# Optimization experiments

Measured on AMD Instinct MI355X. Metric: run time of the kernel, lower is better.

## Reference

```python
import jax, jax.numpy as jnp
from jax import lax

D_MODEL = 1024
BATCH = 8
SEQ = 2048
DEPTH = 2

MIX_WIDTH = D_MODEL // 2
N_BRANCH = 3
A_HEAD_DIM = 64
A_HEADS = MIX_WIDTH // A_HEAD_DIM
A_WIDTH = A_HEADS * A_HEAD_DIM
A_RANK_W = 64
A_RANK_A = 64
A_RANK_G = 128
A_GN_EPS = 64e-5
B_KEY_DIM = 128
B_VAL_DIM = 128
B_HEADS = MIX_WIDTH // B_VAL_DIM
B_WIDTH = B_HEADS * B_VAL_DIM
B_CHUNK = 64
C_HEAD_DIM = 64
C_HEADS = MIX_WIDTH // C_HEAD_DIM
C_KV_HEADS = 2
C_WIDTH = C_HEADS * C_HEAD_DIM
IDX_HEADS = 4
IDX_DIM = C_HEAD_DIM
TOPK_MAX = 256
Q_BLOCK = 128
ROPE_THETA = 10000.0
D_FF = 2816
CONV_WIDTH = 3
NORM_EPS = 1e-6

A_COLS = 3 * A_WIDTH + A_RANK_W + A_RANK_A + A_RANK_G
B_COLS = 4 * B_WIDTH
C_COLS = C_WIDTH + 2 * C_KV_HEADS * C_HEAD_DIM + IDX_HEADS * IDX_DIM + IDX_DIM + IDX_HEADS
GATE_COLS = N_BRANCH * D_MODEL
IN_COLS = A_COLS + B_COLS + C_COLS + GATE_COLS


F32 = jnp.float32


def _split(t, sizes):
    out, start = [], 0
    for s in sizes:
        out.append(t[..., start:start + s])
        start += s
    return out


def rms_norm(x, g):
    xf = x.astype(F32)
    y = xf * lax.rsqrt(jnp.mean(xf * xf, axis=-1, keepdims=True) + NORM_EPS)
    return (y * g.astype(F32)).astype(x.dtype)


def token_shift(p):
    return jnp.pad(p, ((0, 0), (1, 0), (0, 0)))[:, :-1]


def rope_tables(seq, dim):
    half = dim // 2
    inv_freq = ROPE_THETA ** (-jnp.arange(half, dtype=F32) * (2.0 / dim))
    ang = jnp.arange(seq, dtype=F32)[:, None] * inv_freq[None, :]
    return jnp.cos(ang), jnp.sin(ang)


def apply_rope(t, cos, sin):
    half = t.shape[-1] // 2
    tf = t.astype(F32)
    t1, t2 = tf[..., :half], tf[..., half:]
    c, s = cos[None, :, None, :], sin[None, :, None, :]
    return jnp.concatenate([t1 * c - t2 * s, t2 * c + t1 * s], axis=-1).astype(t.dtype)


def rwkv7_scan(r, w, k, v, a, b):
    bsz, _, heads, n = r.shape

    def step(state, inp):
        r_t, w_t, k_t, v_t, a_t, b_t = inp
        sa = jnp.einsum('bhij,bhj->bhi', state, a_t)
        state = (state * w_t[:, :, None, :] + sa[..., None] * b_t[:, :, None, :]
                 + v_t[..., None] * k_t[:, :, None, :])
        return state, jnp.einsum('bhij,bhj->bhi', state, r_t)

    xs = tuple(jnp.moveaxis(t, 1, 0) for t in (r, w, k, v, a, b))
    _, ys = lax.scan(step, jnp.zeros((bsz, heads, n, n), F32), xs)
    return jnp.moveaxis(ys, 0, 1)


def rwkv7_branch(p, mu, w0, w_up, a0, a_up, g_up, k_k, k_a, r_k, gn_g, gn_b):
    bsz, seq, _ = p.shape
    p = p + (token_shift(p) - p) * mu
    r, k, v, wd, ad, gd = _split(p, (A_WIDTH, A_WIDTH, A_WIDTH, A_RANK_W, A_RANK_A, A_RANK_G))
    w_log = -jax.nn.softplus(-(w0 + jnp.tanh(wd) @ w_up).astype(F32)) - 0.5
    decay = jnp.exp(-jnp.exp(w_log))
    a = jax.nn.sigmoid((a0 + ad @ a_up).astype(F32))
    g = jax.nn.sigmoid(gd) @ g_up

    def hd(t):
        return t.astype(F32).reshape(bsz, seq, A_HEADS, A_HEAD_DIM)

    kk = hd(k * k_k)
    kk = kk * lax.rsqrt(jnp.maximum(jnp.sum(kk * kk, axis=-1, keepdims=True), 1e-24))
    k_mod = hd(k.astype(F32) * (1.0 + (a - 1.0) * k_a.astype(F32)))
    r_h, v_h, a_h = hd(r), hd(v), hd(a)
    y = rwkv7_scan(r_h, hd(decay), k_mod, v_h, -kk, kk * a_h)
    mean = jnp.mean(y, axis=-1, keepdims=True)
    var = jnp.mean(jnp.square(y - mean), axis=-1, keepdims=True)
    y = ((y - mean) * lax.rsqrt(var + A_GN_EPS)).reshape(bsz, seq, A_WIDTH)
    y = y * gn_g.astype(F32) + gn_b.astype(F32)
    bonus = jnp.sum(r_h * k_mod * r_k.astype(F32), axis=-1, keepdims=True) * v_h
    y = y + bonus.reshape(bsz, seq, A_WIDTH)
    return (y * g.astype(F32)).astype(p.dtype)


def hgrn2_chunk_step(state, inp):
    q, k, g, v = inp
    b = jnp.cumsum(g, axis=2)
    causal = jnp.tril(jnp.ones((B_CHUNK, B_CHUNK), dtype=bool))
    diff = b[:, :, :, None, :] - b[:, :, None, :, :]
    decay = jnp.exp(jnp.where(causal[:, :, None], diff, -jnp.inf))
    scores = jnp.einsum('bhtd,bhsd,bhtsd->bhts', q, k, decay)
    o = (jnp.einsum('bhts,bhsv->bhtv', scores, v)
         + jnp.einsum('bhtd,bhdv->bhtv', q * jnp.exp(b), state))
    b_end = b[:, :, -1:, :]
    state = (state * jnp.exp(b_end)[:, :, 0, :, None]
             + jnp.einsum('bhsd,bhsv->bhdv', k * jnp.exp(b_end - b), v))
    return state, o


def hgrn2_branch(p, lb, gn_g):
    bsz, seq, _ = p.shape
    q, f, i, g = _split(p, (B_WIDTH, B_WIDTH, B_WIDTH, B_WIDTH))
    f = f.astype(F32)
    lb = lb.astype(F32)
    log_f = jnp.logaddexp(jnp.log(lb), jnp.log1p(-lb) + jax.nn.log_sigmoid(f))
    k_in = (1.0 - lb) * jax.nn.sigmoid(-f)
    n_chunk = seq // B_CHUNK

    def chunks(t, d):
        return t.astype(F32).reshape(bsz, n_chunk, B_CHUNK, B_HEADS, d).transpose(1, 0, 3, 2, 4)

    s0 = jnp.zeros((bsz, B_HEADS, B_KEY_DIM, B_VAL_DIM), F32)
    _, o = lax.scan(hgrn2_chunk_step, s0,
                    (chunks(q, B_KEY_DIM), chunks(k_in, B_KEY_DIM),
                     chunks(log_f, B_KEY_DIM), chunks(i, B_VAL_DIM)))
    o = o.transpose(1, 0, 3, 2, 4).reshape(bsz, seq, B_HEADS, B_VAL_DIM)
    o = o * lax.rsqrt(jnp.mean(o * o, axis=-1, keepdims=True) + NORM_EPS)
    o = o.reshape(bsz, seq, B_WIDTH) * gn_g.astype(F32) * jax.nn.silu(g.astype(F32))
    return o.astype(p.dtype)


def dsa_branch(p, cos, sin):
    bsz, seq, _ = p.shape
    kv_w = C_KV_HEADS * C_HEAD_DIM
    q, k, v, qi, ki, wi = _split(p, (C_WIDTH, kv_w, kv_w, IDX_HEADS * IDX_DIM, IDX_DIM, IDX_HEADS))
    q = apply_rope(q.reshape(bsz, seq, C_HEADS, C_HEAD_DIM), cos, sin)
    k = apply_rope(k.reshape(bsz, seq, C_KV_HEADS, C_HEAD_DIM), cos, sin)
    v = v.reshape(bsz, seq, C_KV_HEADS, C_HEAD_DIM)
    qi = apply_rope(qi.reshape(bsz, seq, IDX_HEADS, IDX_DIM), cos, sin)
    ki = apply_rope(ki[:, :, None, :], cos, sin)[:, :, 0, :].astype(F32)
    wi = wi.astype(F32) * (IDX_HEADS ** -0.5) * (IDX_DIM ** -0.5)
    n_blk = seq // Q_BLOCK
    k_sel = min(TOPK_MAX, seq // 4)
    group = C_HEADS // C_KV_HEADS
    s_pos = jnp.arange(seq)

    def blockify(t):
        return jnp.moveaxis(t.reshape(bsz, n_blk, Q_BLOCK, *t.shape[2:]), 1, 0)

    def attend(args):
        qb, qib, wib, t0 = args
        t_pos = t0 + jnp.arange(Q_BLOCK)
        causal = s_pos[None, :] <= t_pos[:, None]
        dots = jnp.einsum('bqhd,bsd->bqhs', qib.astype(F32), ki)
        score = jnp.einsum('bqhs,bqh->bqs', jax.nn.relu(dots), wib)
        score = jnp.where(causal[None], score, -jnp.inf)
        _, idx = lax.top_k(score, k_sel)
        kg = jax.vmap(lambda kb, ib: kb[ib])(k, idx)
        vg = jax.vmap(lambda vb, ib: vb[ib])(v, idx)
        valid = idx <= t_pos[None, :, None]
        qg = qb.reshape(bsz, Q_BLOCK, C_KV_HEADS, group, C_HEAD_DIM)
        logits = jnp.einsum('bqcgd,bqkcd->bqcgk', qg, kg).astype(F32) * (C_HEAD_DIM ** -0.5)
        logits = jnp.where(valid[:, :, None, None, :], logits, -jnp.inf)
        prob = jax.nn.softmax(logits, axis=-1).astype(vg.dtype)
        out = jnp.einsum('bqcgk,bqkcd->bqcgd', prob, vg)
        return out.reshape(bsz, Q_BLOCK, C_WIDTH)

    outs = lax.map(attend, (blockify(q), blockify(qi), blockify(wi),
                            jnp.arange(n_blk, dtype=jnp.int32) * Q_BLOCK))
    return jnp.moveaxis(outs, 0, 1).reshape(bsz, seq, C_WIDTH).astype(p.dtype)


def conv_glu(h, w_up, conv_w, conv_b, w_down):
    seq = h.shape[1]
    up = h @ w_up
    up_pad = jnp.pad(up, ((0, 0), (CONV_WIDTH - 1, 0), (0, 0)))
    c = conv_b
    for j in range(CONV_WIDTH):
        c = c + conv_w[j] * up_pad[:, j:j + seq]
    gate, val = _split(c, (D_FF, D_FF))
    return (jax.nn.silu(gate) * val) @ w_down


def setup_inputs(seed: int = 0) -> dict:
    key = jax.random.key(seed)
    ks = iter(jax.random.split(key, 32))

    def nrm(shape, scale):
        return jax.random.normal(next(ks), shape, F32) * scale

    def uni(shape, lo, hi):
        return jax.random.uniform(next(ks), shape, F32, lo, hi)

    f2 = 2 * D_FF
    return {
        'x': nrm((BATCH, SEQ, D_MODEL), 1.0),
        'norm_mix_g': 1.0 + nrm((DEPTH, D_MODEL), 0.02),
        'w_in': nrm((DEPTH, D_MODEL, IN_COLS), D_MODEL ** -0.5),
        'a_mu': uni((DEPTH, A_COLS), 0.0, 1.0),
        'a_w0': uni((DEPTH, A_WIDTH), -5.0, 0.0),
        'a_w_up': nrm((DEPTH, A_RANK_W, A_WIDTH), 0.5 * A_RANK_W ** -0.5),
        'a_a0': nrm((DEPTH, A_WIDTH), 0.5),
        'a_a_up': nrm((DEPTH, A_RANK_A, A_WIDTH), 0.5 * A_RANK_A ** -0.5),
        'a_g_up': nrm((DEPTH, A_RANK_G, A_WIDTH), A_RANK_G ** -0.5),
        'a_k_k': 0.85 + nrm((DEPTH, A_WIDTH), 0.05),
        'a_k_a': 1.0 + nrm((DEPTH, A_WIDTH), 0.05),
        'a_r_k': nrm((DEPTH, A_HEADS, A_HEAD_DIM), 0.1),
        'a_gn_g': 1.0 + nrm((DEPTH, A_WIDTH), 0.02),
        'a_gn_b': nrm((DEPTH, A_WIDTH), 0.02),
        'b_lb_logits': nrm((DEPTH, B_HEADS * B_KEY_DIM), 1.0),
        'b_gn_g': 1.0 + nrm((DEPTH, B_WIDTH), 0.02),
        'w_branch': nrm((DEPTH, N_BRANCH, MIX_WIDTH, D_MODEL), MIX_WIDTH ** -0.5),
        'w_o': nrm((DEPTH, D_MODEL, D_MODEL), D_MODEL ** -0.5),
        'norm_ffn_g': 1.0 + nrm((DEPTH, D_MODEL), 0.02),
        'w_up': nrm((DEPTH, D_MODEL, f2), D_MODEL ** -0.5),
        'conv_w': nrm((DEPTH, CONV_WIDTH, f2), CONV_WIDTH ** -0.5),
        'conv_b': nrm((DEPTH, f2), 0.02),
        'w_down': nrm((DEPTH, D_FF, D_MODEL), D_FF ** -0.5),
        'norm_final_g': 1.0 + nrm((D_MODEL,), 0.02),
    }


def reference(x, norm_mix_g, w_in, a_mu, a_w0, a_w_up, a_a0, a_a_up, a_g_up, a_k_k, a_k_a,
              a_r_k, a_gn_g, a_gn_b, b_lb_logits, b_gn_g, w_branch, w_o, norm_ffn_g,
              w_up, conv_w, conv_b, w_down, norm_final_g):
    bsz, seq, _ = x.shape
    cos, sin = rope_tables(seq, C_HEAD_DIM)
    lb_cum = jnp.cumsum(jax.nn.softmax(b_lb_logits.astype(F32), axis=0), axis=0)
    lower_bounds = lb_cum - lb_cum[0]
    h = x
    for layer in range(DEPTH):
        u = rms_norm(h, norm_mix_g[layer])
        p = u @ w_in[layer]
        p_a, p_b, p_c, p_gate = _split(p, (A_COLS, B_COLS, C_COLS, GATE_COLS))
        y_a = rwkv7_branch(p_a, a_mu[layer], a_w0[layer], a_w_up[layer], a_a0[layer],
                           a_a_up[layer], a_g_up[layer], a_k_k[layer], a_k_a[layer],
                           a_r_k[layer], a_gn_g[layer], a_gn_b[layer])
        y_b = hgrn2_branch(p_b, lower_bounds[layer], b_gn_g[layer])
        y_c = dsa_branch(p_c, cos, sin)
        ys = jnp.stack([y_a, y_b, y_c], axis=2)
        branch = jnp.einsum('bsnc,ncd->bsnd', ys, w_branch[layer])
# ... rest of the reference not shown
```

## Files before the change

kernel.hip:

```cpp
#include <hip/hip_runtime.h>
#include <hip/hip_cooperative_groups.h>
#include <cstdio>
#include <cstdint>
namespace cg = cooperative_groups;

#ifndef PHMASK
#define PHMASK 2047
#endif
#ifndef REPMASK
#define REPMASK 0
#endif
#ifndef PROBE_DOUBLE
#define PROBE_DOUBLE 0
#endif
#ifndef PROBE_SCAN2
#define PROBE_SCAN2 0
#endif
#ifndef TKMASK
#define TKMASK 7
#endif
#ifndef MK_SINGLE
#define MK_SINGLE 1
#endif

// ... 230 lines not shown
                    unsigned long long m0 = 0ull, m1 = 0ull;
                    if (!first) { m0 = __hip_atomic_load(mp, __ATOMIC_RELAXED, __HIP_MEMORY_SCOPE_AGENT); m1 = __hip_atomic_load(mp + 1, __ATOMIC_RELAXED, __HIP_MEMORY_SCOPE_AGENT); }
                    const unsigned ga = (unsigned)g0, gb = (unsigned)(g0 >> 32), gc = (unsigned)g1, gd = (unsigned)(g1 >> 32);
                    const unsigned ma = (unsigned)m0, mb = (unsigned)(m0 >> 32), mc = (unsigned)m1, md = (unsigned)(m1 >> 32);
                    u32x4 w;
                    w.x = cvt_pk_bf16(bflo(ma) + bflo(ga) * v0[0], bfhi(ma) + bfhi(ga) * v0[1]);
                    w.y = cvt_pk_bf16(bflo(mb) + bflo(gb) * v0[2], bfhi(mb) + bfhi(gb) * v0[3]);
                    w.z = cvt_pk_bf16(bflo(mc) + bflo(gc) * v1[0], bfhi(mc) + bfhi(gc) * v1[1]);
                    w.w = cvt_pk_bf16(bflo(md) + bflo(gd) * v1[2], bfhi(md) + bfhi(gd) * v1[3]);
                    *(u32x4*)(rowb + COL_MRG + bj * HALF) = w;
                }
            }
    }
};
struct EpiResid {
    const float* base; float* out;
    __device__ __forceinline__ void operator()(AccT& acc, const Unit& u, int wr, int wc, int fr, int fq) const {
        const int row0 = u.pm * BM + wr * 64 + fr, colb = u.pn * BM + wc * 32 + 8 * fq;
#pragma unroll
        for (int ai = 0; ai < 2; ++ai)
#pragma unroll
            for (int m = 0; m < 4; ++m) {
                const size_t off = (size_t)(row0 + ai * HALF + m * 16) * DM + colb;
#pragma unroll
                for (int bj = 0; bj < 2; ++bj) {
                    const f32x4 b0 = *(const f32x4*)(base + off + bj * HALF), b1 = *(const f32x4*)(base + off + bj * HALF + 4);
                    *(f32x4*)(out + off + bj * HALF) = b0 + acc[ai][bj][m][0];
                    *(f32x4*)(out + off + bj * HALF + 4) = b1 + acc[ai][bj][m][1];
                }
            }
    }
};
struct EpiUp {
    bf16_t* P; float* HALO; const float* cw; const float* cb;
    __device__ __forceinline__ void operator()(AccT& acc, const Unit& u, int wr, int wc, int fr_in, int fq_in) const {
        int fr = fr_in, fq = fq_in;
        asm volatile("" : "+v"(fr), "+v"(fq));
        const int row0 = u.pm * BM + wr * 64 + fr;
        const int jb = u.pn * 128 + wc * 32 + 8 * fq;
#pragma unroll
        for (int ai = 0; ai < 2; ++ai) {
            const int s = u.pm * 4 + ai * 2 + wr;
#pragma unroll
            for (int bj = 0; bj < 2; ++bj)
#pragma unroll
                for (int n = 0; n < 2; ++n) {
                    const int colp = u.pn * BM + bj * HALF + wc * 32 + 8 * fq + 4 * n;
                    if (fr < 2) *(f32x4*)(HALO + (size_t)(s * 4 + fr) * F2 + colp) = acc[ai][bj][0][n];
                    if (fr >= 14) *(f32x4*)(HALO + (size_t)(s * 4 + fr - 12) * F2 + colp) = acc[ai][bj][3][n];
                }
        }
#pragma unroll
        for (int ai = 0; ai < 2; ++ai)
#pragma unroll
            for (int m = 0; m < 4; ++m) {
                const int row = row0 + ai * HALF + m * 16;
#pragma unroll
                for (int n = 0; n < 2; ++n) {
                    f32x4 cv[2];
                    asm volatile("" ::: "memory");
#pragma unroll
                    for (int bj = 0; bj < 2; ++bj) {
                        const int co = bj * DFF + jb + 4 * n;
                        const f32x4 w0 = *(const f32x4*)(cw + co), w1 = *(const f32x4*)(cw + F2 + co), w2 = *(const f32x4*)(cw + 2 * F2 + co), bb = *(const f32x4*)(cb + co);
#pragma unroll
                        for (int e = 0; e < 4; ++e) {
                            const float cur = acc[ai][bj][m][n][e];
                            const float prv = m > 0 ? acc[ai][bj][m > 0 ? m - 1 : 0][n][e] : 0.f;
                            const float a1 = dpp_mov<0x121>(cur), a2 = dpp_mov<0x122>(cur), b1 = dpp_mov<0x121>(prv), b2 = dpp_mov<0x122>(prv);
                            const float p1 = fr >= 1 ? a1 : b1, p2 = fr >= 2 ? a2 : b2;
                            cv[bj][e] = bb[e] + w0[e] * p2 + w1[e] * p1 + w2[e] * cur;
                        }
                        __builtin_amdgcn_sched_barrier(0);
                    }
                    const f32x4 g0 = cv[0], v0 = cv[1];
                    u32x2 w;
                    w.x = cvt_pk_bf16(g0[0] * sigmoidf_(g0[0]) * v0[0], g0[1] * sigmoidf_(g0[1]) * v0[1]);
                    w.y = cvt_pk_bf16(g0[2] * sigmoidf_(g0[2]) * v0[2], g0[3] * sigmoidf_(g0[3]) * v0[3]);
                    if (!(m == 0 && fr < 2)) *(u32x2*)(P + (size_t)row * LDP + COL_ACT + jb + 4 * n) = w;
                    __builtin_amdgcn_sched_barrier(0);
                }
            }
    }
};
}

struct Ctx {
    const float* in[24]; float* out; unsigned char* ws;
    bf16_t* P; bf16_t* VT; float* HALO; float* ROPE;
    bf16_t *Win, *Wg, *Wbr, *Wo, *Wup, *Wdn;
    int tid, lane, wave, G, bid;
};

__device__ __forceinline__ int srccol(int mode, int n) {
    if (mode == 0) return n;
    if (mode == 2) return 4932 + n;
    if (mode == 3) { const int tile = n >> 8, w = n & 255, j = tile * 128 + (w & 127); return (w < 128) ? j : DFF + j; }
    if (n < 3840) return n;
    const int c = n - 3840;
    if (c >= 1092) return -1;
    if (c < 640 || (c >= 768 && c < 1088)) { const int base = c & ~63, i = c & 63; return 3840 + base + (i >> 1) + 32 * (i & 1); }
    return 3840 + c;
}
__device__ __forceinline__ void tr_item(const float* W, int ldw, int K, int N, bf16_t* WT, int mode, int item, LAS float* scr, int lane) {
    const int nblk = N / 32, kb = item / nblk, nb = item % nblk, k0 = 64 * kb, n0 = 32 * nb;
    const int sc = srccol(mode, n0 + (lane & 31));
#pragma unroll 8
    for (int i = 0; i < 32; ++i) { const int kk = 2 * i + (lane >> 5); scr[kk * 33 + (lane & 31)] = (sc >= 0) ? W[(size_t)(k0 + kk) * ldw + sc] : 0.f; }
    asm volatile("s_waitcnt lgkmcnt(0)" ::: "memory");
    const int c = lane & 7;
#pragma unroll
    for (int j = 0; j < 4; ++j) { const int n = (lane >> 3) + 8 * j; const LAS float* s = scr + (8 * c) * 33 + n;
        u32x4 o; o.x = pk2(s[0 * 33], s[1 * 33]); o.y = pk2(s[2 * 33], s[3 * 33]); o.z = pk2(s[4 * 33], s[5 * 33]); o.w = pk2(s[6 * 33], s[7 * 33]);
        *(u32x4*)(WT + (size_t)(n0 + n) * K + k0 + 8 * c) = o; }
    asm volatile("s_waitcnt lgkmcnt(0)" ::: "memory");
}
__device__ __forceinline__ void rms_row(const float* xrow, const float* g, bf16_t* obf, float* of32, int lane) {
    const f32x4* xr = (const f32x4*)xrow + lane; const f32x4* gr = (const f32x4*)g + lane;
    f32x4 v[4]; float s = 0.f;
#pragma unroll
    for (int j = 0; j < 4; ++j) { v[j] = xr[64 * j]; s += (v[j].x * v[j].x + v[j].y * v[j].y) + (v[j].z * v[j].z + v[j].w * v[j].w); }
    const float rs = 1.f / sqrtf(wave_sum(s) * (1.f / DM) + 1e-6f);
#pragma unroll
    for (int j = 0; j < 4; ++j) {
        const f32x4 gg = gr[64 * j]; const f32x4 o = v[j] * rs * gg;
        if (obf) { u32x2 w; w.x = pk2(o.x, o.y); w.y = pk2(o.z, o.w); *((u32x2*)obf + lane + 64 * j) = w; }
        else *((f32x4*)of32 + lane + 64 * j) = o;
    }
}
__device__ __forceinline__ void phase_prep(const Ctx& X, LAS unsigned char* lds, int layer) {
    LAS float* scr = (LAS float*)(lds + X.wave * 8448);
    const int gw = X.bid * 8 + X.wave, NGW = X.G * 8;
    constexpr int I_IN = 16 * 160, I_G = 16 * 96, I_BR = 8 * 32, I_O = 16 * 32, I_UP = 16 * 176, I_DN = 44 * 32;
    constexpr int NITEMS = I_IN + I_G + 3 * I_BR + I_O + I_UP + I_DN;
    const float* w_in = X.in[2] + (size_t)layer * DM * IN_COLS;
    const float* w_br = X.in[16] + (size_t)layer * 3 * 512 * DM;
    const float* w_o = X.in[17] + (size_t)layer * DM * DM;
    const float* w_up = X.in[19] + (size_t)layer * DM * F2;
    const float* w_dn = X.in[22] + (size_t)layer * DFF * DM;
    for (int it = gw; it < NITEMS; it += NGW) {
        int r = it;
        if (r < I_IN) { tr_item(w_in, IN_COLS, DM, 5120, X.Win, 1, r, scr, X.lane); continue; } r -= I_IN;
        if (r < I_G) { tr_item(w_in, IN_COLS, DM, 3072, X.Wg, 2, r, scr, X.lane); continue; } r -= I_G;
        if (r < 3 * I_BR) { const int b = r / I_BR; tr_item(w_br + (size_t)b * 512 * DM, DM, 512, DM, X.Wbr + (size_t)b * DM * 512, 0, r % I_BR, scr, X.lane); continue; } r -= 3 * I_BR;
        if (r < I_O) { tr_item(w_o, DM, DM, DM, X.Wo, 0, r, scr, X.lane); continue; } r -= I_O;
        if (r < I_UP) { tr_item(w_up, F2, DM, F2, X.Wup, 3, r, scr, X.lane); continue; } r -= I_UP;
        tr_item(w_dn, DM, DFF, DM, X.Wdn, 0, r, scr, X.lane);
    }
    const float* h = (layer == 0) ? X.in[0] : X.out;
    const float* g = X.in[1] + (size_t)layer * DM;
    for (int m = gw; m < T_TOK; m += NGW) rms_row(h + (size_t)m * DM, g, X.P + (size_t)m * LDP, nullptr, X.lane);
    if (layer == 0) {
        for (int idx = X.bid * 512 + X.tid; idx < SEQ * 32; idx += X.G * 512) {
            const int t = idx >> 5, p = idx & 31;
            const float inv = exp2f(-(float)p * 0.03125f * 13.287712379549449f);
            const float ang = (float)t * inv;
            const double rev = (double)ang * 0.15915494309189535;
            const float fr = (float)(rev - floor(rev));
            X.ROPE[2 * idx] = __builtin_amdgcn_cosf(fr); X.ROPE[2 * idx + 1] = __builtin_amdgcn_sinf(fr);
        }
    }
}

__device__ __forceinline__ float wave_sum_fast(float x) {
    x = red16(x);
    const float r0 = __builtin_bit_cast(float, __builtin_amdgcn_readlane(__builtin_bit_cast(int, x), 0)), r1 = __builtin_bit_cast(float, __builtin_amdgcn_readlane(__builtin_bit_cast(int, x), 16));
    const float r2 = __builtin_bit_cast(float, __builtin_amdgcn_readlane(__builtin_bit_cast(int, x), 32)), r3 = __builtin_bit_cast(float, __builtin_amdgcn_readlane(__builtin_bit_cast(int, x), 48));
    return (r0 + r1) + (r2 + r3);
}
#define LDS_BAR() do { asm volatile("s_waitcnt lgkmcnt(0)" ::: "memory"); __builtin_amdgcn_s_barrier(); asm volatile("" ::: "memory"); } while (0)
constexpr int RW_TS = 16, RW_NCH = SEQ / RW_TS, RW_BUF = 33280;
__device__ __forceinline__ void phase_rwkv_pre(const Ctx& X, LAS unsigned char* lds, int layer) {
    LAS float* Rr = (LAS float*)(lds);           LAS float* Kk = (LAS float*)(lds + 4096);   LAS float* Vv = (LAS float*)(lds + 8192);
    LAS float* W1 = (LAS float*)(lds + 12288);   LAS float* AS = (LAS float*)(lds + 16384);
    LAS bf16_t* WDb = (LAS bf16_t*)(lds + 20480);
    LAS bf16_t* ADb = (LAS bf16_t*)(lds + 22784);
    LAS bf16_t* WTu = (LAS bf16_t*)(lds + 25088);
    LAS bf16_t* WTa = (LAS bf16_t*)(lds + 34304);
    LAS float* MU = (LAS float*)(lds + 43520);
    const int tid = X.tid, lane = tid & 63, wv = X.wave;
    const float* mu = X.in[3] + layer * 1792;
    const float* w0 = X.in[4] + layer * 512;   const float* w_up = X.in[5] + (size_t)layer * 64 * 512;
    const float* a0 = X.in[6] + layer * 512;   const float* a_up = X.in[7] + (size_t)layer * 64 * 512;
    const float* k_k = X.in[9] + layer * 512;  const float* k_a = X.in[10] + layer * 512;  const float* r_k = X.in[11] + layer * 512;
    const bf16_t* BND = (const bf16_t*)(X.ws + WS_BND);
    float* SCAL = (float*)(X.ws + WS_SCAL);
    const int ln = lane & 15, lg = lane >> 4;
    int last_h = -1;
    float p_kk = 0.f, p_ka = 0.f, p_rk = 0.f, q_w0 = 0.f, q_a0 = 0.f;
    const int c = tid & 63, tg = tid >> 6;
    u32x4 pc4[2], pp4[2]; bool have_pf = false;
    pc4[0] = pc4[1] = pp4[0] = pp4[1] = (u32x4){0u, 0u, 0u, 0u};
#define PRE_LOAD(uu) do { const int h_ = (uu) & 7, tile_ = (uu) >> 3; _Pragma("unroll") for (int it = 0; it < 2; ++it) { const int idx = tid + 512 * it; pc4[it] = (u32x4){0u, 0u, 0u, 0u}; pp4[it] = (u32x4){0u, 0u, 0u, 0u}; \
        if (idx < 16 * 40) { const int tt = idx / 40, vv = idx - tt * 40; \
            const int col = vv < 8 ? h_ * 64 + 8 * vv : (vv < 16 ? 512 + h_ * 64 + 8 * (vv - 8) : (vv < 24 ? 1024 + h_ * 64 + 8 * (vv - 16) : 1536 + 8 * (vv - 24))); \
            const size_t row = (size_t)tile_ * 16 + tt; pc4[it] = *(const u32x4*)(X.P + row * LDP + COL_PA + col); \
            if (tt > 0) pp4[it] = *(const u32x4*)(X.P + (row - 1) * LDP + COL_PA + col); else if ((tile_ & 127) != 0) pp4[it] = *(const u32x4*)(BND + (size_t)(tile_ - 1) * 1792 + col); } } } while (0)
#pragma unroll 1
    for (int u = X.bid; u < 8192; u += X.G) {
        const int h = u & 7, tile = u >> 3, hc = h * 64 + c;
        if (h != last_h) {
            __syncthreads();
            for (int idx = tid; idx < 64 * 64; idx += 512) { const int m = idx >> 6, cc = idx & 63;
                WTu[cc * 72 + m] = (bf16_t)f2bf(w_up[m * 512 + h * 64 + cc]); WTa[cc * 72 + m] = (bf16_t)f2bf(a_up[m * 512 + h * 64 + cc]); }
            if (tid < 320) { const int cc = tid; const int col = cc < 64 ? h * 64 + cc : (cc < 128 ? 512 + h * 64 + cc - 64 : (cc < 192 ? 1024 + h * 64 + cc - 128 : 1536 + cc - 192)); MU[cc] = mu[col]; }
            p_kk = k_k[hc]; p_ka = k_a[hc]; p_rk = r_k[hc];
            q_w0 = w0[h * 64 + 16 * (wv & 3) + ln]; q_a0 = a0[h * 64 + 16 * (wv & 3) + ln];
            last_h = h;
            __syncthreads();
        }
        if (!have_pf) { PRE_LOAD(u); }
#pragma unroll
        for (int it = 0; it < 2; ++it) {
            const int idx = tid + 512 * it;
            if (idx < 16 * 40) {
                const int tt = idx / 40, vv = idx - tt * 40, cc0 = 8 * vv;
                const u32x4 c4 = pc4[it], p4 = pp4[it];
                const f32x4 m0 = *(const LAS f32x4*)&MU[cc0], m1 = *(const LAS f32x4*)&MU[cc0 + 4];
                float cur[8], prv[8], val[8];
                cur[0] = bflo(c4.x); cur[1] = bfhi(c4.x); cur[2] = bflo(c4.y); cur[3] = bfhi(c4.y); cur[4] = bflo(c4.z); cur[5] = bfhi(c4.z); cur[6] = bflo(c4.w); cur[7] = bfhi(c4.w);
                prv[0] = bflo(p4.x); prv[1] = bfhi(p4.x); prv[2] = bflo(p4.y); prv[3] = bfhi(p4.y); prv[4] = bflo(p4.z); prv[5] = bfhi(p4.z); prv[6] = bflo(p4.w); prv[7] = bfhi(p4.w);
#pragma unroll
                for (int e = 0; e < 8; ++e) val[e] = cur[e] + (prv[e] - cur[e]) * (e < 4 ? m0[e & 3] : m1[e & 3]);
                if (vv < 24) {
#pragma unroll
                    for (int e = 0; e < 8; ++e) val[e] = bf2f((bf16_t)f2bf(val[e]));
                    LAS float* dst = (vv < 8 ? Rr : (vv < 16 ? Kk : Vv)) + tt * 64 + 8 * (vv & 7);
                    *(LAS f32x4*)dst = (f32x4){val[0], val[1], val[2], val[3]}; *(LAS f32x4*)(dst + 4) = (f32x4){val[4], val[5], val[6], val[7]};
                } else {
                    const int lr0 = 8 * (vv - 24);
                    LAS bf16_t* dst;
                    if (lr0 < 64) { dst = WDb + tt * 72 + lr0;
#pragma unroll
                        for (int e = 0; e < 8; ++e) { const float ex = __expf(2.f * val[e]); val[e] = 1.f - 2.f / (ex + 1.f); } }
                    else dst = ADb + tt * 72 + lr0 - 64;
                    u32x4 o; o.x = pk2(val[0], val[1]); o.y = pk2(val[2], val[3]); o.z = pk2(val[4], val[5]); o.w = pk2(val[6], val[7]);
                    *(LAS u32x4*)dst = o;
                }
            }
        }
        have_pf = false;
        if (u + X.G < 8192 && ((u + X.G) & 7) == h) { PRE_LOAD(u + X.G); have_pf = true; }
        LDS_BAR();
        if (wv < 4) {
            const int nt = wv, chm = 16 * nt + ln;
            f32x4 cw_ = (f32x4){0.f, 0.f, 0.f, 0.f}, ca_ = cw_;
#pragma unroll
            for (int ks = 0; ks < 2; ++ks) {
                const bf16x8 xa = *(const LAS bf16x8*)&WDb[ln * 72 + ks * 32 + 8 * lg], xb = *(const LAS bf16x8*)&WTu[(16 * nt + ln) * 72 + ks * 32 + 8 * lg];
                cw_ = __builtin_amdgcn_mfma_f32_16x16x32_bf16(xa, xb, cw_, 0, 0, 0);
                const bf16x8 ya = *(const LAS bf16x8*)&ADb[ln * 72 + ks * 32 + 8 * lg], yb = *(const LAS bf16x8*)&WTa[(16 * nt + ln) * 72 + ks * 32 + 8 * lg];
                ca_ = __builtin_amdgcn_mfma_f32_16x16x32_bf16(ya, yb, ca_, 0, 0, 0);
            }
#pragma unroll
            for (int r = 0; r < 4; ++r) {
                const int tt = 4 * lg + r;
                const float z = -(q_w0 + cw_[r]);
                const float sp = fmaxf(z, 0.f) + __logf(1.f + __expf(-fabsf(z)));
                const float e = __expf(-sp - 0.5f);
                W1[tt * 64 + chm] = bf2f((bf16_t)f2bf(-expm1f(-e)));
                AS[tt * 64 + chm] = bf2f((bf16_t)f2bf(sigmoidf_(q_a0 + ca_[r])));
            }
        }
        LDS_BAR();
#pragma unroll
        for (int q = 0; q < 2; ++q) {
            const int tt = 2 * tg + q;
            const size_t row = (size_t)tile * 16 + tt;
            const float w1 = W1[tt * 64 + c], a = AS[tt * 64 + c];
            const float kraw = Kk[tt * 64 + c], r = Rr[tt * 64 + c], v = Vv[tt * 64 + c];
            const float kk0 = kraw * p_kk;
            const float inv = 1.f / sqrtf(fmaxf(wave_sum_fast(kk0 * kk0), 1e-24f));
            const float kk = kk0 * inv;
            const float kmod = kraw * (1.f + (a - 1.f) * p_ka);
            const float bvec = kk * a;
            const float br = wave_sum_fast(bvec * r), kr = wave_sum_fast(kmod * r), bonus = wave_sum_fast(r * kmod * p_rk);
            bf16_t* rp_ = X.P + row * LDP;
            rp_[COL_PA + hc] = (bf16_t)f2bf(r); rp_[COL_PA + 512 + hc] = (bf16_t)f2bf(kraw); rp_[COL_PA + 1024 + hc] = (bf16_t)f2bf(v);
            rp_[hc] = (bf16_t)f2bf(w1); rp_[512 + hc] = (bf16_t)f2bf(a);
            if (c == 0) *(f32x4*)(SCAL + (row * 8 + h) * 4) = (f32x4){inv, br, kr, bonus};
        }
        LDS_BAR();
    }
}

__device__ __forceinline__ void rwkv_task(const Ctx& X, LAS unsigned char* lds, int layer, int b, int h) {
    LAS bf16_t* GDb = (LAS bf16_t*)(lds + 66560);
    LAS bf16_t* WTg = (LAS bf16_t*)(lds + 70912);
    LAS float* BON = (LAS float*)(lds + 88320);
    const int tid = X.tid, lane = tid & 63;
    const bool helper = X.wave >= 4;
    const int ht = tid & 255;
    const float* mu = X.in[3] + layer * 1792;
    const float* g_up = X.in[8] + (size_t)layer * 128 * 512;
    const float* k_k = X.in[9] + layer * 512;  const float* k_a = X.in[10] + layer * 512;
    const float* gn_g = X.in[12] + layer * 512; const float* gn_b = X.in[13] + layer * 512;
    const float* SCAL = (const float*)(X.ws + WS_SCAL);
    const int tt_h = ht >> 4, cg4 = (ht & 15) * 4;
    const f32x4 p_kk = *(const f32x4*)(k_k + h * 64 + cg4), p_ka = *(const f32x4*)(k_a + h * 64 + cg4);
    const f32x4 p_gg = *(const f32x4*)(gn_g + h * 64 + cg4), p_gb = *(const f32x4*)(gn_b + h * 64 + cg4);
    const int gv8 = (ht & 15) * 8;
// ... 531 lines not shown
        }
    }
#undef DSA_GLOAD
#undef DSA_LSTORE
    __syncthreads();
}

__device__ __forceinline__ void phase_mixers(const Ctx& X0, LAS unsigned char* lds, int layer) {
#pragma unroll 1
    for (int task = X0.bid; task < 128; task += X0.G) {
        Ctx X = X0;
        { int t_ = threadIdx.x; asm volatile("" : "+v"(t_)); X.tid = t_; X.lane = t_ & 63; }
        if (task < 64) { if (TKMASK & 1) rwkv_task(X, lds, layer, task >> 3, task & 7); }
        else { const int k = task - 64; if (TKMASK & 2) hgrn_task(X, lds, layer, k >> 3, (k >> 1) & 3, k & 1); }
    }
    volatile LAS unsigned* tw = (volatile LAS unsigned*)(lds + LDS_BYTES - 128);
    unsigned* ctr = (unsigned*)(X0.ws + WS_BAR + 14336) + 16 * layer;
#pragma unroll 1
    for (;;) {
        Ctx X = X0;
        { int t_ = threadIdx.x; asm volatile("" : "+v"(t_)); X.tid = t_; X.lane = t_ & 63; }
        __syncthreads();
        if (threadIdx.x == 0) tw[0] = __hip_atomic_fetch_add(ctr, 1u, __ATOMIC_RELAXED, __HIP_MEMORY_SCOPE_AGENT);
        __syncthreads();
        const int t = (int)tw[0];
        if (t >= 256) break;
        if (TKMASK & 4) dsa_tile(X, lds, t & 7, 64 * (31 - (t >> 3)));
    }
}

__device__ __forceinline__ void phase_hgrn_post(const Ctx& X, int layer) {
    const int gw = X.bid * 8 + X.wave, NGW = X.G * 8;
    const float* gn = X.in[15] + layer * 512;
    for (int it = gw; it < T_TOK * 4; it += NGW) {
        const int t = it >> 2, h = it & 3;
        bf16_t* rowp = X.P + (size_t)t * LDP;
        unsigned* op = (unsigned*)(rowp + COL_YB + h * 128) + X.lane;
        const unsigned ow = *op, gwd = *((const unsigned*)(rowp + COL_PB + 1536 + h * 128) + X.lane);
        const float o0 = bflo(ow), o1 = bfhi(ow), g0 = bflo(gwd), g1 = bfhi(gwd);
        const float rs = 1.f / sqrtf(wave_sum(o0 * o0 + o1 * o1) * (1.f / 128.f) + 1e-6f);
        const float y0 = o0 * rs * gn[h * 128 + 2 * X.lane] * (g0 * sigmoidf_(g0)), y1 = o1 * rs * gn[h * 128 + 2 * X.lane + 1] * (g1 * sigmoidf_(g1));
        *op = pk2(y0, y1);
    }
}

__device__ __forceinline__ void phase_fixup(const Ctx& X, int layer) {
    const float* cw = X.in[20] + (size_t)layer * 3 * F2; const float* cb = X.in[21] + (size_t)layer * F2;
    for (int idx = X.bid * 512 + X.tid; idx < 256 * 2 * DFF; idx += X.G * 512) {
        const int j = idx % DFF, sr = idx / DFF, s = sr >> 1, r = sr & 1;
        const int colg = (j >> 7) * 256 + (j & 127), colv = colg + 128;
        const bool seq0 = (s & 31) == 0;
        const float* H = X.HALO;
        float res[2];
#pragma unroll
        for (int part = 0; part < 2; ++part) {
            const int cp = part ? colv : colg, co = part * DFF + j;
            const float u0 = H[(size_t)(s * 4 + r) * F2 + cp];
            float u1, u2;
            if (r == 0) { u1 = seq0 ? 0.f : H[(size_t)((s - 1) * 4 + 3) * F2 + cp]; u2 = seq0 ? 0.f : H[(size_t)((s - 1) * 4 + 2) * F2 + cp]; }
            else { u1 = H[(size_t)(s * 4 + 0) * F2 + cp]; u2 = seq0 ? 0.f : H[(size_t)((s - 1) * 4 + 3) * F2 + cp]; }
            res[part] = cb[co] + cw[co] * u2 + cw[F2 + co] * u1 + cw[2 * F2 + co] * u0;
        }
        const float a = res[0] * sigmoidf_(res[0]) * res[1];
        X.P[(size_t)(s * 64 + r) * LDP + COL_ACT + j] = (bf16_t)f2bf(a);
    }
}

#define XB_TMO      128
#define XB_XCNT(j)  (256  + 64 * (j))
#define XB_XSUB(j)  (1280 + 64 * (j))
#define XB_XGEN(j)  (2304 + 64 * (j))
#define XB_TOP      3328
#define XB_TOPGEN   3392
#define XCD_BAR_WORDS 3456
#define XB_SPIN_CAP (1u << 22)
// ... 51 lines not shown
}

__global__ void __launch_bounds__(512, 2) mk_fwd(Args args) {
    extern __shared__ __attribute__((aligned(16))) unsigned char lds_raw[];
    LAS unsigned char* lds = (LAS unsigned char*)lds_raw;
    Ctx X;
#pragma unroll
    for (int i = 0; i < 24; ++i) X.in[i] = args.in[i];
    X.out = args.out; X.ws = args.ws;
    X.P = (bf16_t*)(args.ws + WS_P); X.VT = (bf16_t*)(args.ws + WS_VT); X.HALO = (float*)(args.ws + WS_HALO); X.ROPE = (float*)(args.ws + WS_ROPE);
    X.Win = (bf16_t*)(args.ws + WS_WIN); X.Wg = (bf16_t*)(args.ws + WS_WG); X.Wbr = (bf16_t*)(args.ws + WS_WBR);
    X.Wo = (bf16_t*)(args.ws + WS_WO); X.Wup = (bf16_t*)(args.ws + WS_WUP); X.Wdn = (bf16_t*)(args.ws + WS_WDN);
    X.tid = threadIdx.x; X.lane = X.tid & 63; X.wave = __builtin_amdgcn_readfirstlane(X.tid >> 6); X.G = gridDim.x; X.bid = blockIdx.x;

#if PROBE_DOUBLE
    for (int ph2 = args.ph_lo * 2; ph2 < args.ph_hi * 2; ++ph2) {
        const int ph = ph2 >> 1;
        const int layer = ph / 11, sub = ph % 11;
        const bool skip_ = (ph2 & 1) && !(ph < 22 && ((REPMASK >> sub) & 1));
#else
    volatile LAS unsigned* bst = (volatile LAS unsigned*)(lds + LDS_BYTES - 64);
    if (threadIdx.x < 2) bst[threadIdx.x] = 0u;
    __syncthreads();
    XcdBarrier gbar = xcd_barrier_post((unsigned*)(args.ws + WS_BAR), bst);
    for (int ph = args.ph_lo; ph < args.ph_hi; ++ph) {
        const int layer = ph / 11, sub = ph % 11;
        const bool skip_ = false;
#endif
        { int t_ = threadIdx.x; asm volatile("" : "+v"(t_)); X.tid = t_; X.lane = t_ & 63; }

        if (skip_) {
        } else if (ph == 22 && (PHMASK & 1024)) {
            const int gw = X.bid * 8 + X.wave, NGW = X.G * 8;
            for (int m = gw; m < T_TOK; m += NGW) rms_row(X.out + (size_t)m * DM, X.in[23], nullptr, X.out + (size_t)m * DM, X.lane);
        } else if (sub == 0 && (PHMASK & 1)) {
            phase_prep(X, lds, layer);
        } else if (sub == 1 && (PHMASK & 2)) {
            pg8::Gemm g{X.P, X.Win, LDP, DM, DM}; pg8::StaticOrder S; S.init(T_TOK, 5120, X.G, X.bid);
            pg8::EpiInProj E{X.P, X.VT, X.ROPE, (bf16_t*)(X.ws + WS_BND)};
            pg8::gemm_phase<pg8::EpiInProj, true>(lds, g, S, E, X.tid);
        } else if (sub == 2 && (PHMASK & 4)) {
            phase_rwkv_pre(X, lds, layer);
        } else if (sub == 3 && (PHMASK & 4)) {
            phase_mixers(X, lds, layer);
        } else if (sub == 4 && (PHMASK & 8)) {
            phase_hgrn_post(X, layer);
            { const int gw = X.bid * 8 + X.wave, NGW = X.G * 8; const float* hh = (layer == 0) ? X.in[0] : X.out; const float* g = X.in[1] + (size_t)layer * DM;
              for (int m = gw; m < T_TOK; m += NGW) rms_row(hh + (size_t)m * DM, g, X.P + (size_t)m * LDP, nullptr, X.lane); }
        } else if (sub == 5 && (PHMASK & 16)) {
#pragma unroll 1
            for (int br = 0; br < 3; ++br) {
                { pg8::Gemm g{X.P, X.Wg + (size_t)br * DM * DM, LDP, DM, DM}; pg8::StaticOrder S; S.init(T_TOK, DM, X.G, X.bid);
                  int t_ = X.tid; asm volatile("" : "+v"(t_));
                  pg8::EpiGate E{X.P}; pg8::gemm_phase<pg8::EpiGate, true>(lds, g, S, E, t_); }
                { const int ycol = br == 0 ? COL_YA : (br == 1 ? COL_YB : COL_YC);
                  pg8::Gemm g{X.P + ycol, X.Wbr + (size_t)br * DM * 512, LDP, 512, 512}; pg8::StaticOrder S; S.init(T_TOK, DM, X.G, X.bid);
                  int t_ = X.tid; asm volatile("" : "+v"(t_));
                  pg8::EpiMergeAcc E{X.P, br == 0 ? 1 : 0}; pg8::gemm_phase<pg8::EpiMergeAcc, true>(lds, g, S, E, t_); }
            }
        } else if (sub == 6 && (PHMASK & 32)) {
            pg8::Gemm g{X.P + COL_MRG, X.Wo, LDP, DM, DM}; pg8::StaticOrder S; S.init(T_TOK, DM, X.G, X.bid);
            pg8::EpiResid E{layer == 0 ? X.in[0] : X.out, X.out};
            pg8::gemm_phase<pg8::EpiResid, true>(lds, g, S, E, X.tid);
        } else if (sub == 7 && (PHMASK & 64)) {
            const int gw = X.bid * 8 + X.wave, NGW = X.G * 8;
            const float* g = X.in[18] + (size_t)layer * DM;
            for (int m = gw; m < T_TOK; m += NGW) rms_row(X.out + (size_t)m * DM, g, X.P + (size_t)m * LDP, nullptr, X.lane);
        } else if (sub == 8 && (PHMASK & 128)) {
            pg8::Gemm g{X.P, X.Wup, LDP, DM, DM}; pg8::StaticOrder S; S.init(T_TOK, F2, X.G, X.bid);
            pg8::EpiUp E{X.P, X.HALO, X.in[20] + (size_t)layer * 3 * F2, X.in[21] + (size_t)layer * F2};
            pg8::gemm_phase<pg8::EpiUp, true>(lds, g, S, E, X.tid);
        } else if (sub == 9 && (PHMASK & 256)) {
            phase_fixup(X, layer);
        } else if (sub == 10 && (PHMASK & 512)) {
            pg8::Gemm g{X.P + COL_ACT, X.Wdn, LDP, DFF, DFF}; pg8::StaticOrder S; S.init(T_TOK, DM, X.G, X.bid);
            pg8::EpiResid E{X.out, X.out};
            pg8::gemm_phase<pg8::EpiResid, true>(lds, g, S, E, X.tid);
        }
#if PROBE_DOUBLE
        if (ph2 + 1 < args.ph_hi * 2) cg::this_grid().sync();
#else
        if (ph + 1 < args.ph_hi) { if (ph == args.ph_lo) cg::this_grid().sync(); else xcd_barrier(gbar); }
#endif
    }
}

extern "C" void kernel_launch(void* const* d_in, const int* in_sizes, int n_in, void* d_out, int out_size, void* d_ws, size_t ws_size, hipStream_t stream) {
    static int grid = 0;
    if (grid == 0) {
        int dev = 0, cus = 0, per_cu = 0;
        (void)hipGetDevice(&dev);
        (void)hipDeviceGetAttribute(&cus, hipDeviceAttributeMultiprocessorCount, dev);
        if (hipFuncSetAttribute((const void*)mk_fwd, hipFuncAttributeMaxDynamicSharedMemorySize, LDS_BYTES) != hipSuccess) fprintf(stderr, "kernel_launch: hipFuncSetAttribute failed\n");
        if (hipOccupancyMaxActiveBlocksPerMultiprocessor(&per_cu, (const void*)mk_fwd, 512, LDS_BYTES) != hipSuccess || per_cu < 1) { fprintf(stderr, "kernel_launch: occupancy query gave %d\n", per_cu); per_cu = 1; }
        (void)hipGetLastError();
        grid = cus * 1;
        if (grid <= 0) grid = 256;
        if (ws_size < (size_t)268435456) fprintf(stderr, "kernel_launch: workspace too small (%zu)\n", ws_size);
    }
    Args a{};
    for (int i = 0; i < 24; ++i) a.in[i] = (const float*)d_in[i];
    a.out = (float*)d_out; a.ws = (unsigned char*)d_ws;
#if MK_SINGLE
// ... 13 lines not shown
```

Baseline: 3.327 ms.

## Batch RMSNorm rows, stage conv weights in LDS, widen RWKV pre tiles

Adds a batched rms_pass that loads four rows per wave before reducing, so more memory loads are in flight in every RMSNorm phase, and applies the same batching to the HGRN post-norm. The ConvGLU up-projection epilogue now stages the conv weights and bias for its column tile in LDS once, instead of reading them from global memory per fragment. The RWKV pre-phase tile grows from 16 to 32 tokens, so all eight waves do MFMA work and the loop runs half as many iterations. The cost is extra registers and LDS, plus an added barrier in the epilogue.

```diff
diff --git a/kernel.hip b/kernel.hip
--- a/kernel.hip
+++ b/kernel.hip
@@ -286,12 +286,19 @@
     }
 };
 struct EpiUp {
-    bf16_t* P; float* HALO; const float* cw; const float* cb;
+    bf16_t* P; float* HALO; const float* cw; const float* cb; LAS float* CW;
     __device__ __forceinline__ void operator()(AccT& acc, const Unit& u, int wr, int wc, int fr_in, int fq_in) const {
         int fr = fr_in, fq = fq_in;
         asm volatile("" : "+v"(fr), "+v"(fq));
         const int row0 = u.pm * BM + wr * 64 + fr;
         const int jb = u.pn * 128 + wc * 32 + 8 * fq;
+        {
+            const int tl = (wr * 4 + wc) * 64 + fq * 16 + fr;
+#pragma unroll
+            for (int it = 0; it < 2; ++it) { const int k = tl + 512 * it, p = k >> 8, col = k & 255, co = (col >> 7) * DFF + u.pn * 128 + (col & 127);
+                CW[k] = (p < 3) ? cw[p * F2 + co] : cb[co]; }
+            asm volatile("s_waitcnt lgkmcnt(0)" ::: "memory"); __builtin_amdgcn_s_barrier(); asm volatile("" ::: "memory");
+        }
 #pragma unroll
         for (int ai = 0; ai < 2; ++ai) {
             const int s = u.pm * 4 + ai * 2 + wr;
@@ -312,11 +319,10 @@
 #pragma unroll
                 for (int n = 0; n < 2; ++n) {
                     f32x4 cv[2];
-                    asm volatile("" ::: "memory");
 #pragma unroll
                     for (int bj = 0; bj < 2; ++bj) {
-                        const int co = bj * DFF + jb + 4 * n;
-                        const f32x4 w0 = *(const f32x4*)(cw + co), w1 = *(const f32x4*)(cw + F2 + co), w2 = *(const f32x4*)(cw + 2 * F2 + co), bb = *(const f32x4*)(cb + co);
+                        const int cl = bj * 128 + wc * 32 + 8 * fq + 4 * n;
+                        const f32x4 w0 = *(const LAS f32x4*)&CW[cl], w1 = *(const LAS f32x4*)&CW[256 + cl], w2 = *(const LAS f32x4*)&CW[512 + cl], bb = *(const LAS f32x4*)&CW[768 + cl];
 #pragma unroll
                         for (int e = 0; e < 4; ++e) {
                             const float cur = acc[ai][bj][m][n][e];
@@ -380,6 +386,37 @@
         const f32x4 gg = gr[64 * j]; const f32x4 o = v[j] * rs * gg;
         if (obf) { u32x2 w; w.x = pk2(o.x, o.y); w.y = pk2(o.z, o.w); *((u32x2*)obf + lane + 64 * j) = w; }
         else *((f32x4*)of32 + lane + 64 * j) = o;
+    }
+}
+__device__ __forceinline__ void rms_pass(const Ctx& X, const float* src, const float* g, bf16_t* obf, float* of32) {
+    const int gw = X.bid * 8 + X.wave, NGW = X.G * 8, lane = X.lane;
+    const f32x4* gr = (const f32x4*)g + lane;
+    f32x4 gg[4];
+#pragma unroll
+    for (int j = 0; j < 4; ++j) gg[j] = gr[64 * j];
+#pragma unroll 1
+    for (int m = gw; m < T_TOK; m += 4 * NGW) {
+        f32x4 v[4][4]; float ss[4]; int mr[4];
+#pragma unroll
+        for (int r = 0; r < 4; ++r) { mr[r] = m + r * NGW; const int ml = mr[r] < T_TOK ? mr[r] : m; const f32x4* x = (const f32x4*)(src + (size_t)ml * DM) + lane;
+#pragma unroll
+            for (int j = 0; j < 4; ++j) v[r][j] = x[64 * j]; }
+#pragma unroll
+        for (int r = 0; r < 4; ++r) { float a = 0.f;
+#pragma unroll
+            for (int j = 0; j < 4; ++j) a += (v[r][j].x * v[r][j].x + v[r][j].y * v[r][j].y) + (v[r][j].z * v[r][j].z + v[r][j].w * v[r][j].w);
+            ss[r] = 1.f / sqrtf(wave_sum(a) * (1.f / DM) + 1e-6f); }
+#pragma unroll
+        for (int r = 0; r < 4; ++r) {
+            if (mr[r] < T_TOK) {
+#pragma unroll
+                for (int j = 0; j < 4; ++j) {
+                    const f32x4 o = v[r][j] * ss[r] * gg[j];
+                    if (obf) { u32x2 w; w.x = pk2(o.x, o.y); w.y = pk2(o.z, o.w); *((u32x2*)(obf + (size_t)mr[r] * LDP) + lane + 64 * j) = w; }
+                    else *((f32x4*)(of32 + (size_t)mr[r] * DM) + lane + 64 * j) = o;
+                }
+            }
+        }
     }
 }
 __device__ __forceinline__ void phase_prep(const Ctx& X, LAS unsigned char* lds, int layer) {
@@ -403,7 +440,7 @@
     }
     const float* h = (layer == 0) ? X.in[0] : X.out;
     const float* g = X.in[1] + (size_t)layer * DM;
-    for (int m = gw; m < T_TOK; m += NGW) rms_row(h + (size_t)m * DM, g, X.P + (size_t)m * LDP, nullptr, X.lane);
+    rms_pass(X, h, g, X.P, nullptr);
     if (layer == 0) {
         for (int idx = X.bid * 512 + X.tid; idx < SEQ * 32; idx += X.G * 512) {
             const int t = idx >> 5, p = idx & 31;
@@ -425,13 +462,13 @@
 #define LDS_BAR() do { asm volatile("s_waitcnt lgkmcnt(0)" ::: "memory"); __builtin_amdgcn_s_barrier(); asm volatile("" ::: "memory"); } while (0)
 constexpr int RW_TS = 16, RW_NCH = SEQ / RW_TS, RW_BUF = 33280;
 __device__ __forceinline__ void phase_rwkv_pre(const Ctx& X, LAS unsigned char* lds, int layer) {
-    LAS float* Rr = (LAS float*)(lds);           LAS float* Kk = (LAS float*)(lds + 4096);   LAS float* Vv = (LAS float*)(lds + 8192);
-    LAS float* W1 = (LAS float*)(lds + 12288);   LAS float* AS = (LAS float*)(lds + 16384);
-    LAS bf16_t* WDb = (LAS bf16_t*)(lds + 20480);
-    LAS bf16_t* ADb = (LAS bf16_t*)(lds + 22784);
-    LAS bf16_t* WTu = (LAS bf16_t*)(lds + 25088);
-    LAS bf16_t* WTa = (LAS bf16_t*)(lds + 34304);
-    LAS float* MU = (LAS float*)(lds + 43520);
+    LAS float* Rr = (LAS float*)(lds);           LAS float* Kk = (LAS float*)(lds + 8192);   LAS float* Vv = (LAS float*)(lds + 16384);
+    LAS float* W1 = (LAS float*)(lds + 24576);   LAS float* AS = (LAS float*)(lds + 32768);
+    LAS bf16_t* WDb = (LAS bf16_t*)(lds + 40960);
+    LAS bf16_t* ADb = (LAS bf16_t*)(lds + 45568);
+    LAS bf16_t* WTu = (LAS bf16_t*)(lds + 50176);
+    LAS bf16_t* WTa = (LAS bf16_t*)(lds + 59392);
+    LAS float* MU = (LAS float*)(lds + 68608);
     const int tid = X.tid, lane = tid & 63, wv = X.wave;
     const float* mu = X.in[3] + layer * 1792;
     const float* w0 = X.in[4] + layer * 512;   const float* w_up = X.in[5] + (size_t)layer * 64 * 512;
@@ -443,31 +480,31 @@
     int last_h = -1;
     float p_kk = 0.f, p_ka = 0.f, p_rk = 0.f, q_w0 = 0.f, q_a0 = 0.f;
     const int c = tid & 63, tg = tid >> 6;
-    u32x4 pc4[2], pp4[2]; bool have_pf = false;
-    pc4[0] = pc4[1] = pp4[0] = pp4[1] = (u32x4){0u, 0u, 0u, 0u};
-#define PRE_LOAD(uu) do { const int h_ = (uu) & 7, tile_ = (uu) >> 3; _Pragma("unroll") for (int it = 0; it < 2; ++it) { const int idx = tid + 512 * it; pc4[it] = (u32x4){0u, 0u, 0u, 0u}; pp4[it] = (u32x4){0u, 0u, 0u, 0u}; \
-        if (idx < 16 * 40) { const int tt = idx / 40, vv = idx - tt * 40; \
+    u32x4 pc4[3], pp4[3]; bool have_pf = false;
+    pc4[0] = pc4[1] = pc4[2] = pp4[0] = pp4[1] = pp4[2] = (u32x4){0u, 0u, 0u, 0u};
+#define PRE_LOAD(uu) do { const int h_ = (uu) & 7, tp_ = (uu) >> 3; _Pragma("unroll") for (int it = 0; it < 3; ++it) { const int idx = tid + 512 * it; pc4[it] = (u32x4){0u, 0u, 0u, 0u}; pp4[it] = (u32x4){0u, 0u, 0u, 0u}; \
+        if (idx < 32 * 40) { const int tt = idx / 40, vv = idx - tt * 40; \
             const int col = vv < 8 ? h_ * 64 + 8 * vv : (vv < 16 ? 512 + h_ * 64 + 8 * (vv - 8) : (vv < 24 ? 1024 + h_ * 64 + 8 * (vv - 16) : 1536 + 8 * (vv - 24))); \
-            const size_t row = (size_t)tile_ * 16 + tt; pc4[it] = *(const u32x4*)(X.P + row * LDP + COL_PA + col); \
-            if (tt > 0) pp4[it] = *(const u32x4*)(X.P + (row - 1) * LDP + COL_PA + col); else if ((tile_ & 127) != 0) pp4[it] = *(const u32x4*)(BND + (size_t)(tile_ - 1) * 1792 + col); } } } while (0)
-#pragma unroll 1
-    for (int u = X.bid; u < 8192; u += X.G) {
-        const int h = u & 7, tile = u >> 3, hc = h * 64 + c;
+            const size_t row = (size_t)tp_ * 32 + tt; pc4[it] = *(const u32x4*)(X.P + row * LDP + COL_PA + col); \
+            if (tt > 0) pp4[it] = *(const u32x4*)(X.P + (row - 1) * LDP + COL_PA + col); else if ((tp_ & 63) != 0) pp4[it] = *(const u32x4*)(BND + (size_t)(2 * tp_ - 1) * 1792 + col); } } } while (0)
+#pragma unroll 1
+    for (int u = X.bid; u < 4096; u += X.G) {
+        const int h = u & 7, tp = u >> 3, hc = h * 64 + c;
         if (h != last_h) {
             __syncthreads();
             for (int idx = tid; idx < 64 * 64; idx += 512) { const int m = idx >> 6, cc = idx & 63;
                 WTu[cc * 72 + m] = (bf16_t)f2bf(w_up[m * 512 + h * 64 + cc]); WTa[cc * 72 + m] = (bf16_t)f2bf(a_up[m * 512 + h * 64 + cc]); }
             if (tid < 320) { const int cc = tid; const int col = cc < 64 ? h * 64 + cc : (cc < 128 ? 512 + h * 64 + cc - 64 : (cc < 192 ? 1024 + h * 64 + cc - 128 : 1536 + cc - 192)); MU[cc] = mu[col]; }
             p_kk = k_k[hc]; p_ka = k_a[hc]; p_rk = r_k[hc];
-            q_w0 = w0[h * 64 + 16 * (wv & 3) + ln]; q_a0 = a0[h * 64 + 16 * (wv & 3) + ln];
+            q_w0 = w0[h * 64 + 16 * (wv >> 1) + ln]; q_a0 = a0[h * 64 + 16 * (wv >> 1) + ln];
             last_h = h;
             __syncthreads();
         }
         if (!have_pf) { PRE_LOAD(u); }
 #pragma unroll
-        for (int it = 0; it < 2; ++it) {
+        for (int it = 0; it < 3; ++it) {
             const int idx = tid + 512 * it;
-            if (idx < 16 * 40) {
+            if (idx < 32 * 40) {
                 const int tt = idx / 40, vv = idx - tt * 40, cc0 = 8 * vv;
                 const u32x4 c4 = pc4[it], p4 = pp4[it];
                 const f32x4 m0 = *(const LAS f32x4*)&MU[cc0], m1 = *(const LAS f32x4*)&MU[cc0 + 4];
@@ -494,21 +531,21 @@
             }
         }
         have_pf = false;
-        if (u + X.G < 8192 && ((u + X.G) & 7) == h) { PRE_LOAD(u + X.G); have_pf = true; }
+        if (u + X.G < 4096 && ((u + X.G) & 7) == h) { PRE_LOAD(u + X.G); have_pf = true; }
         LDS_BAR();
-        if (wv < 4) {
-            const int nt = wv, chm = 16 * nt + ln;
+        {
+            const int mt = wv & 1, nt = wv >> 1, chm = 16 * nt + ln;
             f32x4 cw_ = (f32x4){0.f, 0.f, 0.f, 0.f}, ca_ = cw_;
 #pragma unroll
             for (int ks = 0; ks < 2; ++ks) {
-                const bf16x8 xa = *(const LAS bf16x8*)&WDb[ln * 72 + ks * 32 + 8 * lg], xb = *(const LAS bf16x8*)&WTu[(16 * nt + ln) * 72 + ks * 32 + 8 * lg];
+                const bf16x8 xa = *(const LAS bf16x8*)&WDb[(16 * mt + ln) * 72 + ks * 32 + 8 * lg], xb = *(const LAS bf16x8*)&WTu[(16 * nt + ln) * 72 + ks * 32 + 8 * lg];
                 cw_ = __builtin_amdgcn_mfma_f32_16x16x32_bf16(xa, xb, cw_, 0, 0, 0);
-                const bf16x8 ya = *(const LAS bf16x8*)&ADb[ln * 72 + ks * 32 + 8 * lg], yb = *(const LAS bf16x8*)&WTa[(16 * nt + ln) * 72 + ks * 32 + 8 * lg];
+                const bf16x8 ya = *(const LAS bf16x8*)&ADb[(16 * mt + ln) * 72 + ks * 32 + 8 * lg], yb = *(const LAS bf16x8*)&WTa[(16 * nt + ln) * 72 + ks * 32 + 8 * lg];
                 ca_ = __builtin_amdgcn_mfma_f32_16x16x32_bf16(ya, yb, ca_, 0, 0, 0);
             }
 #pragma unroll
             for (int r = 0; r < 4; ++r) {
-                const int tt = 4 * lg + r;
+                const int tt = 16 * mt + 4 * lg + r;
                 const float z = -(q_w0 + cw_[r]);
                 const float sp = fmaxf(z, 0.f) + __logf(1.f + __expf(-fabsf(z)));
                 const float e = __expf(-sp - 0.5f);
@@ -518,9 +555,9 @@
         }
         LDS_BAR();
 #pragma unroll
-        for (int q = 0; q < 2; ++q) {
-            const int tt = 2 * tg + q;
-            const size_t row = (size_t)tile * 16 + tt;
+        for (int q = 0; q < 4; ++q) {
+            const int tt = 4 * tg + q;
+            const size_t row = (size_t)tp * 32 + tt;
             const float w1 = W1[tt * 64 + c], a = AS[tt * 64 + c];
             const float kraw = Kk[tt * 64 + c], r = Rr[tt * 64 + c], v = Vv[tt * 64 + c];
             const float kk0 = kraw * p_kk;
@@ -1118,15 +1155,26 @@
 __device__ __forceinline__ void phase_hgrn_post(const Ctx& X, int layer) {
     const int gw = X.bid * 8 + X.wave, NGW = X.G * 8;
     const float* gn = X.in[15] + layer * 512;
-    for (int it = gw; it < T_TOK * 4; it += NGW) {
-        const int t = it >> 2, h = it & 3;
-        bf16_t* rowp = X.P + (size_t)t * LDP;
-        unsigned* op = (unsigned*)(rowp + COL_YB + h * 128) + X.lane;
-        const unsigned ow = *op, gwd = *((const unsigned*)(rowp + COL_PB + 1536 + h * 128) + X.lane);
-        const float o0 = bflo(ow), o1 = bfhi(ow), g0 = bflo(gwd), g1 = bfhi(gwd);
-        const float rs = 1.f / sqrtf(wave_sum(o0 * o0 + o1 * o1) * (1.f / 128.f) + 1e-6f);
-        const float y0 = o0 * rs * gn[h * 128 + 2 * X.lane] * (g0 * sigmoidf_(g0)), y1 = o1 * rs * gn[h * 128 + 2 * X.lane + 1] * (g1 * sigmoidf_(g1));
-        *op = pk2(y0, y1);
+#pragma unroll 1
+    for (int it0 = gw; it0 < T_TOK * 4; it0 += 4 * NGW) {
+        unsigned ow[4], gwd[4]; unsigned* op[4];
+#pragma unroll
+        for (int r = 0; r < 4; ++r) {
+            const int it = it0 + r * NGW < T_TOK * 4 ? it0 + r * NGW : it0;
+            const int t = it >> 2, h = it & 3;
+            bf16_t* rowp = X.P + (size_t)t * LDP;
+            op[r] = (unsigned*)(rowp + COL_YB + h * 128) + X.lane;
+            ow[r] = *op[r]; gwd[r] = *((const unsigned*)(rowp + COL_PB + 1536 + h * 128) + X.lane);
+        }
+#pragma unroll
+        for (int r = 0; r < 4; ++r) {
+            const int it = it0 + r * NGW;
+            const int h = it & 3;
+            const float o0 = bflo(ow[r]), o1 = bfhi(ow[r]), g0 = bflo(gwd[r]), g1 = bfhi(gwd[r]);
+            const float rs = 1.f / sqrtf(wave_sum(o0 * o0 + o1 * o1) * (1.f / 128.f) + 1e-6f);
+            const float y0 = o0 * rs * gn[h * 128 + 2 * X.lane] * (g0 * sigmoidf_(g0)), y1 = o1 * rs * gn[h * 128 + 2 * X.lane + 1] * (g1 * sigmoidf_(g1));
+            if (it < T_TOK * 4) *op[r] = pk2(y0, y1);
+        }
     }
 }
 
@@ -1244,7 +1292,7 @@
         if (skip_) {
         } else if (ph == 22 && (PHMASK & 1024)) {
             const int gw = X.bid * 8 + X.wave, NGW = X.G * 8;
-            for (int m = gw; m < T_TOK; m += NGW) rms_row(X.out + (size_t)m * DM, X.in[23], nullptr, X.out + (size_t)m * DM, X.lane);
+            (void)gw; (void)NGW; rms_pass(X, X.out, X.in[23], nullptr, X.out);
         } else if (sub == 0 && (PHMASK & 1)) {
             phase_prep(X, lds, layer);
         } else if (sub == 1 && (PHMASK & 2)) {
@@ -1258,7 +1306,7 @@
         } else if (sub == 4 && (PHMASK & 8)) {
             phase_hgrn_post(X, layer);
             { const int gw = X.bid * 8 + X.wave, NGW = X.G * 8; const float* hh = (layer == 0) ? X.in[0] : X.out; const float* g = X.in[1] + (size_t)layer * DM;
-              for (int m = gw; m < T_TOK; m += NGW) rms_row(hh + (size_t)m * DM, g, X.P + (size_t)m * LDP, nullptr, X.lane); }
+              (void)gw; (void)NGW; rms_pass(X, hh, g, X.P, nullptr); }
         } else if (sub == 5 && (PHMASK & 16)) {
 #pragma unroll 1
             for (int br = 0; br < 3; ++br) {
@@ -1277,10 +1325,10 @@
         } else if (sub == 7 && (PHMASK & 64)) {
             const int gw = X.bid * 8 + X.wave, NGW = X.G * 8;
             const float* g = X.in[18] + (size_t)layer * DM;
-            for (int m = gw; m < T_TOK; m += NGW) rms_row(X.out + (size_t)m * DM, g, X.P + (size_t)m * LDP, nullptr, X.lane);
+            (void)gw; (void)NGW; rms_pass(X, X.out, g, X.P, nullptr);
         } else if (sub == 8 && (PHMASK & 128)) {
             pg8::Gemm g{X.P, X.Wup, LDP, DM, DM}; pg8::StaticOrder S; S.init(T_TOK, F2, X.G, X.bid);
-            pg8::EpiUp E{X.P, X.HALO, X.in[20] + (size_t)layer * 3 * F2, X.in[21] + (size_t)layer * F2};
+            pg8::EpiUp E{X.P, X.HALO, X.in[20] + (size_t)layer * 3 * F2, X.in[21] + (size_t)layer * F2, (LAS float*)(lds + 131072)};
             pg8::gemm_phase<pg8::EpiUp, true>(lds, g, S, E, X.tid);
         } else if (sub == 9 && (PHMASK & 256)) {
             phase_fixup(X, layer);
```

Result: faster. 3.195 ms (-4.0%).
